# Kernel tuning notes

Measured on AMD Instinct MI355X. Metric: run time of the kernel, lower is better.

The kernel has to match this reference:

```python
import jax, jax.numpy as jnp
from jax import lax
import numpy as np

D_MODEL = 1024
BATCH = 32
SEQ = 256
DEPTH = 2
DEC_BATCH = 2
DEC_SEQ = 4096
PAST_LEN = 512

GRID_W = 64
N_EVEN = (DEPTH + 1) // 2
N_ODD = DEPTH // 2
FN_GROUPS = 4
FN_CH = D_MODEL // 2 // FN_GROUPS
FN_WIDTH = FN_GROUPS * FN_CH
NA_HEADS = 8
NA_HEAD_DIM = D_MODEL // 2 // NA_HEADS
NA_WIDTH = NA_HEADS * NA_HEAD_DIM
WIN_R = 8
WIN_C = 16
Q_BLOCK = 128
EVEN_IN = 2 * FN_WIDTH + 4 * NA_WIDTH
RW_HEAD_DIM = 64
RW_HEADS = D_MODEL // RW_HEAD_DIM
DECAY_LORA = 64
AAA_LORA = 64
GATE_LORA = 128
N_LERP = 6
DECAY_SCALE = 0.606531
ALPHA = (2 * DEPTH) ** 0.25
BETA = (8 * DEPTH) ** -0.25
LN_EPS = 1e-6
GN_EPS = 64e-5
NEG_INF = -1e30


def layer_norm(x, g=None, b=None, eps=LN_EPS):
    xf = x.astype(jnp.float32)
    mu = xf.mean(-1, keepdims=True)
    var = jnp.square(xf - mu).mean(-1, keepdims=True)
    y = (xf - mu) * lax.rsqrt(var + eps)
    if g is not None:
        y = y * g.astype(jnp.float32) + b.astype(jnp.float32)
    return y.astype(x.dtype)


def modulation(cvec, w, b):
    m = jax.nn.silu(cvec) @ w + b
    shift, scale, gate = jnp.split(m[:, None, :], 3, axis=-1)
    return shift, scale, gate


def fourier_mix(a):
    B, L, _ = a.shape
    af = a.reshape(B, L, FN_GROUPS, FN_CH).astype(jnp.float32)
    f = jnp.fft.fft2(af, axes=(1, 3), norm='ortho').real
    return f.astype(a.dtype)


def ctx_attention(q, k, v):
    B, S, H, d = q.shape
    nb = S // Q_BLOCK
    qb = jnp.moveaxis(q.reshape(B, nb, Q_BLOCK, H, d), 1, 0)
    scale = d ** -0.5

    def block(qi):
        s = jnp.einsum('bqhd,bkhd->bhqk', qi, k).astype(jnp.float32) * scale
        p = jax.nn.softmax(s, axis=-1).astype(v.dtype)
        return jnp.einsum('bhqk,bkhd->bqhd', p, v)

    o = lax.map(block, qb)
    return jnp.moveaxis(o, 0, 1).reshape(B, S, H, d)


def neighbourhood_attention(q, k, v, k_ctx, v_ctx, rpb):
    B, L, H, d = q.shape
    rows = L // GRID_W
    wr = min(WIN_R, rows)
    r_q = jnp.arange(rows)
    row_idx = jnp.clip(r_q - wr // 2, 0, rows - wr)[:, None] + jnp.arange(wr)[None, :]
    c_q = jnp.arange(GRID_W)
    c_start = jnp.clip(c_q - WIN_C // 2, 0, GRID_W - WIN_C)
    col_in = (c_q[None, :] >= c_start[:, None]) & (c_q[None, :] < c_start[:, None] + WIN_C)
    dr = row_idx - r_q[:, None] + (WIN_R - 1)
    dc = jnp.clip(c_q[None, :] - c_q[:, None] + (WIN_C - 1), 0, 2 * WIN_C - 2)
    bias = rpb.astype(jnp.float32)[:, dr[:, None, :, None], dc[None, :, None, :]]
    bias = jnp.where(col_in[None, None, :, None, :], bias, NEG_INF)
    qg = q.reshape(B, rows, GRID_W, H, d)
    kg = k.reshape(B, rows, GRID_W, H, d)[:, row_idx]
    vg = v.reshape(B, rows, GRID_W, H, d)[:, row_idx]
    scale = d ** -0.5
    s_loc = jnp.einsum('brchd,brwkhd->bhrcwk', qg, kg).astype(jnp.float32) * scale + bias[None]
    s_ctx = jnp.einsum('brchd,bphd->bhrcp', qg, k_ctx).astype(jnp.float32) * scale
    n_loc = wr * GRID_W
    s = jnp.concatenate([s_loc.reshape(B, H, rows, GRID_W, n_loc), s_ctx], axis=-1)
    p = jax.nn.softmax(s, axis=-1).astype(v.dtype)
    p_loc = p[..., :n_loc].reshape(B, H, rows, GRID_W, wr, GRID_W)
    o = (jnp.einsum('bhrcwk,brwkhd->brchd', p_loc, vg)
         + jnp.einsum('bhrcp,bphd->brchd', p[..., n_loc:], v_ctx))
    return o.reshape(B, L, H, d)


def even_mixer(u, w_in, w_fnet, rpb, w_out, ctx_kv):
    B, L, _ = u.shape
    h = u @ w_in
    splits = np.cumsum([FN_WIDTH, FN_WIDTH, NA_WIDTH, NA_WIDTH, NA_WIDTH]).tolist()
    a, za, q, k, v, zb = jnp.split(h, splits, axis=-1)
    a = jnp.einsum('blgc,gce->blge', fourier_mix(a), w_fnet).reshape(B, L, FN_WIDTH) * jax.nn.silu(za)
    q = q.reshape(B, L, NA_HEADS, NA_HEAD_DIM)
    k = k.reshape(B, L, NA_HEADS, NA_HEAD_DIM)
    v = v.reshape(B, L, NA_HEADS, NA_HEAD_DIM)
    if ctx_kv is None:
        o = ctx_attention(q, k, v)
        kv = (k, v)
    else:
        o = neighbourhood_attention(q, k, v, ctx_kv[0], ctx_kv[1], rpb)
        kv = None
    o = o.reshape(B, L, NA_WIDTH) * jax.nn.silu(zb)
    return jnp.concatenate([a, o], axis=-1) @ w_out, kv


def rwkv_mixer(u, rw, init_state):
    B, L, D = u.shape
    H, N = RW_HEADS, RW_HEAD_DIM
    f32 = jnp.float32
    prev = jnp.pad(u, ((0, 0), (1, 0), (0, 0)))[:, :L]
    nxt = jnp.pad(u, ((0, 0), (0, 1), (0, 0)))[:, 1:]
    dx = 0.5 * (prev + nxt) - u
    xr, xw, xk, xv, xa, xg = [u + dx * rw['mu'][i] for i in range(N_LERP)]
    r = xr @ rw['w_rkvz'][0]
    k = xk @ rw['w_rkvz'][1]
    v = xv @ rw['w_rkvz'][2]
    z = u @ rw['w_rkvz'][3]
    wl = rw['w0'][:, None, None, :] + jnp.einsum(
        'eblr,erd->ebld', jnp.tanh(jnp.einsum('bld,edr->eblr', xw, rw['w1'])), rw['w2'])
    decay = jnp.exp(-DECAY_SCALE * jax.nn.sigmoid(wl.astype(f32)))
    a = jax.nn.sigmoid((rw['a0'][:, None, None, :] + jnp.einsum(
        'eblr,erd->ebld', jnp.einsum('bld,edr->eblr', xa, rw['a1']), rw['a2'])).astype(f32))
    g = jax.nn.sigmoid(xg @ rw['g1']) @ rw['g2']
    kf = k.astype(f32)
    rf = r.astype(f32)
    vf = v.astype(f32)

    def heads(t):
        return t.reshape(t.shape[:-1] + (H, N))

    kk = heads(kf * rw['k_k'].astype(f32))
    kk = kk * lax.rsqrt(jnp.sum(kk * kk, axis=-1, keepdims=True) + 1e-12)
    kd = kf[None] * (1.0 + (a - 1.0) * rw['k_a'].astype(f32))

    def both(t):
        return jnp.moveaxis(jnp.stack([t, jnp.flip(t, 1)]), 2, 0)

    def per_dir(t):
        return jnp.moveaxis(jnp.stack([t[0], jnp.flip(t[1], 1)]), 2, 0)

    xs = (both(heads(rf)), per_dir(heads(decay)), per_dir(heads(kd)),
          both(heads(vf)), both(kk), per_dir(heads(a)))

    def step(S, inp):
        r_t, w_t, k_t, v_t, kk_t, a_t = inp
        sa = jnp.einsum('ebhvk,ebhk->ebhv', S, kk_t)
        S = (S * w_t[..., None, :] - sa[..., None] * (kk_t * a_t)[..., None, :]
             + v_t[..., None] * k_t[..., None, :])
        return S, jnp.einsum('ebhvk,ebhk->ebhv', S, r_t)

    if init_state is None:
        S0 = jnp.zeros((2, B, H, N, N), f32)
    else:
        S0 = init_state.astype(f32)
    S_fin, y = lax.scan(step, S0, xs)
    y = jnp.moveaxis(y[:, 0] + jnp.flip(y[:, 1], 0), 0, 1)
    mu = y.mean(-1, keepdims=True)
    var = jnp.square(y - mu).mean(-1, keepdims=True)
    yn = (y - mu) * lax.rsqrt(var + GN_EPS)
    yn = yn * heads(rw['lnx_g'].astype(f32)) + heads(rw['lnx_b'].astype(f32))
    bonus = jnp.sum(heads(rf) * heads(kd.mean(0)) * rw['r_k'].astype(f32), axis=-1, keepdims=True) * heads(vf)
    o = (yn + bonus).reshape(B, L, D).astype(u.dtype) * g * jax.nn.silu(z)
    return o @ rw['w_out'], S_fin


def setup_inputs(seed: int = 0) -> dict:
    key = jax.random.key(seed)
    ks = iter(jax.random.split(key, 40))
    f32 = jnp.float32

    def nrm(shape, std):
        return std * jax.random.normal(next(ks), shape, f32)

    D = D_MODEL
    return {
        'x_prompt': nrm((BATCH, SEQ, D), 1.0),
        'x_sample': nrm((DEC_BATCH, DEC_SEQ, D), 1.0),
        'cache_k': nrm((DEC_BATCH, N_EVEN, PAST_LEN, NA_HEADS, NA_HEAD_DIM), 1.0),
        'cache_v': nrm((DEC_BATCH, N_EVEN, PAST_LEN, NA_HEADS, NA_HEAD_DIM), 1.0),
        'state_rwkv': nrm((DEC_BATCH, N_ODD, 2, RW_HEADS, RW_HEAD_DIM, RW_HEAD_DIM), 0.5),
        'c': nrm((DEC_BATCH, D), 1.0),
        'c_ctx': nrm((D,), 1.0),
        'ada_w': nrm((DEPTH, D, 3 * D), 0.1 * D ** -0.5),
        'ada_b': nrm((DEPTH, 3 * D), 0.01),
        'post_ln_g': 1.0 + nrm((DEPTH, D), 0.01),
        'post_ln_b': nrm((DEPTH, D), 0.01),
        'ev_w_in': nrm((N_EVEN, D, EVEN_IN), D ** -0.5),
        'ev_w_fnet': nrm((N_EVEN, FN_GROUPS, FN_CH, FN_CH), FN_CH ** -0.5),
        'ev_rpb': nrm((N_EVEN, NA_HEADS, 2 * WIN_R - 1, 2 * WIN_C - 1), 0.1),
        'ev_w_out': nrm((N_EVEN, FN_WIDTH + NA_WIDTH, D), BETA * (FN_WIDTH + NA_WIDTH) ** -0.5),
        'rw_mu': jax.random.uniform(next(ks), (N_ODD, N_LERP, D), f32),
        'rw_w_rkvz': nrm((N_ODD, 4, D, D), D ** -0.5),
        'rw_w0': nrm((N_ODD, 2, D), 0.5),
        'rw_w1': nrm((N_ODD, 2, D, DECAY_LORA), D ** -0.5),
        'rw_w2': nrm((N_ODD, 2, DECAY_LORA, D), 0.5 * DECAY_LORA ** -0.5),
        'rw_a0': nrm((N_ODD, 2, D), 0.5),
        'rw_a1': nrm((N_ODD, 2, D, AAA_LORA), D ** -0.5),
        'rw_a2': nrm((N_ODD, 2, AAA_LORA, D), 0.5 * AAA_LORA ** -0.5),
        'rw_g1': nrm((N_ODD, D, GATE_LORA), D ** -0.5),
        'rw_g2': nrm((N_ODD, GATE_LORA, D), GATE_LORA ** -0.5),
        'rw_k_k': 1.0 + nrm((N_ODD, D), 0.1),
        'rw_k_a': 1.0 + nrm((N_ODD, D), 0.1),
        'rw_r_k': nrm((N_ODD, RW_HEADS, RW_HEAD_DIM), 0.1),
        'rw_lnx_g': 1.0 + nrm((N_ODD, D), 0.01),
        'rw_lnx_b': nrm((N_ODD, D), 0.01),
        'rw_w_out': nrm((N_ODD, D, D), BETA * D ** -0.5),
    }


def reference(x_prompt, x_sample, cache_k, cache_v, state_rwkv, c, c_ctx,
              ada_w, ada_b, post_ln_g, post_ln_b,
              ev_w_in, ev_w_fnet, ev_rpb, ev_w_out,
              rw_mu, rw_w_rkvz, rw_w0, rw_w1, rw_w2, rw_a0, rw_a1, rw_a2,
              rw_g1, rw_g2, rw_k_k, rw_k_a, rw_r_k, rw_lnx_g, rw_lnx_b, rw_w_out):

    def rw_params(i):
        return dict(mu=rw_mu[i], w_rkvz=rw_w_rkvz[i], w0=rw_w0[i], w1=rw_w1[i], w2=rw_w2[i],
                    a0=rw_a0[i], a1=rw_a1[i], a2=rw_a2[i], g1=rw_g1[i], g2=rw_g2[i],
                    k_k=rw_k_k[i], k_a=rw_k_a[i], r_k=rw_r_k[i], lnx_g=rw_lnx_g[i],
                    lnx_b=rw_lnx_b[i], w_out=rw_w_out[i])

    def sublayer(l, x, cvec, ctx):
        shift, scale, gate = modulation(cvec, ada_w[l], ada_b[l])
        u = layer_norm(x) * (1 + scale) + shift
        i = l // 2
        if l % 2 == 0:
            out, st = even_mixer(u, ev_w_in[i], ev_w_fnet[i], ev_rpb[i], ev_w_out[i], ctx)
        else:
            out, st = rwkv_mixer(u, rw_params(i), ctx)
        x = layer_norm(ALPHA * x + (1 + gate) * out, post_ln_g[l], post_ln_b[l])
        return x, st

    x = x_prompt
    ks_, vs_, ss_ = [], [], []
    for l in range(DEPTH):
        x, st = sublayer(l, x, c_ctx[None, :], None)
        if l % 2 == 0:
            ks_.append(st[0])
            vs_.append(st[1])
        else:
            ss_.append(jnp.moveaxis(st, 0, 1))
    y_prompt = x
    new_k = jnp.stack(ks_, axis=1)
    new_v = jnp.stack(vs_, axis=1)
    new_state = jnp.stack(ss_, axis=1)

    x = x_sample
    for l in range(DEPTH):
        i = l // 2
        if l % 2 == 0:
            ctx = (cache_k[:, i], cache_v[:, i])
        else:
            ctx = jnp.moveaxis(state_rwkv[:, i], 1, 0)
        x, _ = sublayer(l, x, c, ctx)
    y_sample = x

# ... rest of the reference not shown
```

## Files before the change

kernel.hip:

```cpp
#include <hip/hip_runtime.h>
#include <hip/hip_cooperative_groups.h>
#include <stdint.h>
#include <cstdio>
#include <cstring>
namespace cg = cooperative_groups;

#ifndef FUSED
#define FUSED 1
#endif

typedef unsigned short u16;
typedef __attribute__((ext_vector_type(8))) __bf16 b16x8;
typedef __attribute__((ext_vector_type(16))) float f32x16;
typedef __attribute__((ext_vector_type(4))) unsigned u32x4;
typedef __attribute__((ext_vector_type(2))) unsigned u32x2;
#define DEV __device__ __forceinline__

constexpr int T_CTX = 8192;
constexpr float ALPHA_DN = 1.41421356237f;
constexpr float LOG2E = 1.44269504089f;
constexpr size_t MiB = 1u << 20;
constexpr size_t OFF_MODS = 0, OFF_BAR = 512 * 1024, OFF_BSUM = 1 * MiB;
constexpr size_t OFF_FSMP = 2 * MiB, OFF_U = 66 * MiB, OFF_ABUF = 98 * MiB, OFF_Q = 114 * MiB, OFF_K = 130 * MiB;
constexpr size_t OFF_VTC = 146 * MiB, OFF_VTS = 154 * MiB, OFF_GBUF = 162 * MiB, OFF_BTC = 194 * MiB, OFF_BTS = 210 * MiB;
constexpr size_t OFF_WINT = 226 * MiB, OFF_WOUTT = 232 * MiB, OFF_MCAT = 234 * MiB, OFF_FCTX = 234 * MiB + 256 * 1024;
constexpr size_t OFF_CK = 234 * MiB + 512 * 1024, OFF_CVT = 235 * MiB + 512 * 1024;
constexpr size_t OFF_RKVZT = 237 * MiB, OFF_RWOUTT = 245 * MiB, OFF_W1T = 247 * MiB, OFF_A1T = OFF_W1T + 256 * 1024,
                 OFF_G1T = OFF_W1T + 512 * 1024, OFF_W2T = OFF_W1T + 768 * 1024, OFF_A2T = 248 * MiB,
                 OFF_G2T = 248 * MiB + 256 * 1024, OFF_HW = 248 * MiB + 512 * 1024;
constexpr size_t OFF_U1 = 2 * MiB, OFF_R = 34 * MiB, OFF_K2 = 66 * MiB, OFF_V2 = 98 * MiB, OFF_SZ = 130 * MiB,
                 OFF_YSUM = 162 * MiB, OFF_HA = 226 * MiB, OFF_HG = 230 * MiB;
constexpr size_t OFF_BFOLD = 98 * MiB;
constexpr size_t OFF_Y0B = 98 * MiB, OFF_Y1B = 34 * MiB;
constexpr size_t OFF_DX = 162 * MiB;
constexpr size_t OFF_SEGP = 2 * MiB, OFF_SEGQ = 6 * MiB, OFF_SEGZ = 14 * MiB;
constexpr size_t OUT_NK = 16777216, OUT_NV = 20971520, OUT_ST = 25165824;

constexpr int NTJ = 33;
struct TJob { const float* src; u16* dst; int lds, ldd, tk, tn, start, pad; };

struct Params {
  const float *x_prompt, *x_sample, *cache_k, *cache_v, *state_rwkv, *c, *c_ctx;
  const float *ada_w, *ada_b, *post_g, *post_b, *w_in, *w_fnet, *rpb, *w_out;
  const float *mu, *rkvz, *w0, *w1, *w2, *a0, *a1, *a2, *g1, *g2, *k_k, *k_a, *r_k, *lnx_g, *lnx_b, *rw_out;
  float* out; char* ws;
  int phase_lo, phase_hi, ntr, pad;
  TJob tj[NTJ];
};

typedef __attribute__((ext_vector_type(2))) __bf16 bf16x2_t;
typedef __attribute__((ext_vector_type(2))) float f32x2_t;
DEV unsigned pack2(float a, float b) {
  f32x2_t f = {a, b};
  bf16x2_t r = __builtin_convertvector(f, bf16x2_t);
  return *(unsigned*)&r;
}
DEV u16 f2bf(float f) { return (u16)(pack2(f, 0.f) & 0xffffu); }
DEV float bflo(unsigned w) { return __uint_as_float(w << 16); }
DEV float bfhi(unsigned w) { return __uint_as_float(w & 0xffff0000u); }
DEV float rcp_f(float x) { return __builtin_amdgcn_rcpf(x); }
DEV float sigm(float x) { return rcp_f(1.f + __expf(-x)); }
DEV float silu(float x) { return x * rcp_f(1.f + __expf(-x)); }
DEV float tanh_f(float x) { return 1.f - 2.f * rcp_f(__expf(2.f * x) + 1.f); }
DEV b16x8 ld16(const u16* p) { uint4 v = *(const uint4*)p; return *(b16x8*)&v; }
DEV b16x8 asb(uint4 v) { return *(b16x8*)&v; }
template <int CTRL> DEV float dpp_add(float x) {
  return x + __int_as_float(__builtin_amdgcn_update_dpp(0, __float_as_int(x), CTRL, 0xf, 0xf, true));
}
DEV float allsum8(float x) {
  x = dpp_add<0xB1>(x); x = dpp_add<0x4E>(x); x = dpp_add<0x141>(x);
  return x;
}
DEV float wave_sum(float x) {
  x = dpp_add<0xB1>(x); x = dpp_add<0x4E>(x); x = dpp_add<0x141>(x); x = dpp_add<0x140>(x);
  x += __shfl_xor(x, 16); x += __shfl_xor(x, 32);
  return x;
}
DEV float allsum16(float x) {
  x = dpp_add<0xB1>(x); x = dpp_add<0x4E>(x); x = dpp_add<0x124>(x); x = dpp_add<0x128>(x);
  return x;
}
DEV void lds_barrier() { asm volatile("s_waitcnt lgkmcnt(0)\n\ts_barrier" ::: "memory"); }
DEV int mv_of(int token) { return token < T_CTX ? 0 : 1 + ((token - T_CTX) >> 12); }

template <bool LERP, class EP>
DEV void gemm_tile(const u16* __restrict__ A, int lda, const float* __restrict__ mu, int m0,
                   const u16* __restrict__ B, int ldb, int K, EP ep, char* smem) {
  u16(*sA)[72] = (u16(*)[72])smem;
  u16(*sB)[72] = (u16(*)[72])(smem + 128 * 72 * 2);
  int tid = threadIdx.x;
  asm volatile("" : "+v"(tid));
  const int lane = tid & 63, wave = tid >> 6, wm = wave >> 1, wn = wave & 1;
  const int lr = tid >> 3, lk = (tid & 7) * 8;
  f32x16 acc[2][2];
#pragma unroll
  for (int i = 0; i < 2; i++)
#pragma unroll
    for (int j = 0; j < 2; j++)
#pragma unroll
      for (int r = 0; r < 16; r++) acc[i][j][r] = 0.f;
  u32x4 ra0[4], rb0[4], rp0[4], ra1[4], rb1[4], rp1[4];
  float4 mu00, mu01, mu10, mu11;
  const u16* DXp = nullptr;
  if constexpr (LERP) DXp = (const u16*)(A) + (OFF_DX - OFF_U1) / 2;
#define GLOAD(K0, RA, RB, RP, M0, M1)                                                     \
  {                                                                                       \
    _Pragma("unroll") for (int i = 0; i < 4; i++) {                                       \
      int r = lr + 32 * i;                                                                \
      if constexpr (LERP) {                                                               \
        RA[i] = *(const u32x4*)(A + (size_t)(m0 + r) * lda + (K0) + lk);                  \
        RP[i] = *(const u32x4*)(DXp + (size_t)(m0 + r) * lda + (K0) + lk);                \
      } else {                                                                            \
        RA[i] = *(const u32x4*)(A + (size_t)r * lda + (K0) + lk);                         \
      }                                                                                   \
      RB[i] = *(const u32x4*)(B + (size_t)r * ldb + (K0) + lk);                           \
    }                                                                                     \
    if constexpr (LERP) {                                                                 \
      M0 = *(const float4*)(mu + (K0) + lk);                                              \
      M1 = *(const float4*)(mu + (K0) + lk + 4);                                          \
    }                                                                                     \
  }
#define GSTORE(RA, RB, RP, M0, M1)                                                        \
  {                                                                                       \
    _Pragma("unroll") for (int i = 0; i < 4; i++) {                                       \
      int r = lr + 32 * i;                                                                \
      u32x4 av = RA[i];                                                                   \
      if constexpr (LERP) {                                                               \
        unsigned cu[4] = {RA[i].x, RA[i].y, RA[i].z, RA[i].w};                            \
        unsigned du[4] = {RP[i].x, RP[i].y, RP[i].z, RP[i].w};                            \
        float m[8] = {M0.x, M0.y, M0.z, M0.w, M1.x, M1.y, M1.z, M1.w};                    \
        unsigned o[4];                                                                    \
        _Pragma("unroll") for (int q = 0; q < 4; q++) {                                   \
          const f32x2_t u2 = {bflo(cu[q]), bfhi(cu[q])}, d2 = {bflo(du[q]), bfhi(du[q])}, m2 = {m[2 * q], m[2 * q + 1]}; \
          const f32x2_t x2 = u2 + d2 * m2;                                \
          const bf16x2_t xb = __builtin_convertvector(x2, bf16x2_t);                      \
          o[q] = *(const unsigned*)&xb;                                                   \
        }                                                                                 \
        av = u32x4{o[0], o[1], o[2], o[3]};                                               \
      }                                                                                   \
      *(u32x4*)&sA[r][lk] = av;                                                           \
      *(u32x4*)&sB[r][lk] = RB[i];                                                        \
    }                                                                                     \
  }
#define GCOMPUTE()                                                                        \
  {                                                                                       \
    _Pragma("unroll") for (int ks = 0; ks < 4; ks++) {                                    \
      b16x8 af[2], bf[2];                                                                 \
      _Pragma("unroll") for (int i = 0; i < 2; i++) {                                     \
        af[i] = *(const b16x8*)&sA[wm * 64 + i * 32 + (lane & 31)][ks * 16 + (lane >> 5) * 8]; \
        bf[i] = *(const b16x8*)&sB[wn * 64 + i * 32 + (lane & 31)][ks * 16 + (lane >> 5) * 8]; \
      }                                                                                   \
      _Pragma("unroll") for (int i = 0; i < 2; i++)                                       \
        _Pragma("unroll") for (int j = 0; j < 2; j++)                                     \
          acc[i][j] = __builtin_amdgcn_mfma_f32_32x32x16_bf16(af[i], bf[j], acc[i][j], 0, 0, 0); \
    }                                                                                     \
  }
  GLOAD(0, ra0, rb0, rp0, mu00, mu01);
  GLOAD(64, ra1, rb1, rp1, mu10, mu11);
#pragma unroll 1
  for (int k0 = 0; k0 < K; k0 += 128) {
    __syncthreads();
    GSTORE(ra0, rb0, rp0, mu00, mu01);
    __syncthreads();
    if (k0 + 128 < K) GLOAD(k0 + 128, ra0, rb0, rp0, mu00, mu01);
    GCOMPUTE();
    __syncthreads();
    GSTORE(ra1, rb1, rp1, mu10, mu11);
    __syncthreads();
    if (k0 + 192 < K) GLOAD(k0 + 192, ra1, rb1, rp1, mu10, mu11);
    GCOMPUTE();
  }
#undef GLOAD
#undef GSTORE
#undef GCOMPUTE
  __syncthreads();
  int tide = tid;
  asm volatile("" : "+v"(tide));
  const int lane_e = tide & 63, wv_e = tide >> 6, wm_e = wv_e >> 1, wn_e = wv_e & 1;
  u16* stg = (u16*)smem + wv_e * (64 * 72);
#pragma unroll
  for (int i = 0; i < 2; i++)
#pragma unroll
    for (int j = 0; j < 2; j++)
#pragma unroll
      for (int q = 0; q < 4; q++) {
        const int r = i * 32 + q * 8 + (lane_e >> 5) * 4, c = j * 32 + (lane_e & 31);
        const float v0 = acc[i][j][q * 4 + 0], v1 = acc[i][j][q * 4 + 1], v2 = acc[i][j][q * 4 + 2], v3 = acc[i][j][q * 4 + 3];
        ep.direct(wm_e * 64 + r, wn_e * 64 + c, v0, v1, v2, v3);
        if constexpr (EP::TRANS) {
          *(uint2*)(stg + c * 72 + r) = make_uint2(pack2(ep.act(v0), ep.act(v1)), pack2(ep.act(v2), ep.act(v3)));
        } else {
          const unsigned p01 = pack2(ep.act(v0), ep.act(v1)), p23 = pack2(ep.act(v2), ep.act(v3));
          stg[(r + 0) * 72 + c] = (u16)(p01 & 0xffffu); stg[(r + 1) * 72 + c] = (u16)(p01 >> 16);
          stg[(r + 2) * 72 + c] = (u16)(p23 & 0xffffu); stg[(r + 3) * 72 + c] = (u16)(p23 >> 16);
        }
      }
#pragma unroll
  for (int n = 0; n < 8; n++) {
    const int id = lane_e + 64 * n, rr = id >> 3, cc = (id & 7) * 8;
    const u32x4 v = *(const u32x4*)(stg + rr * 72 + cc);
    if constexpr (EP::TRANS) ep.store(wn_e * 64 + rr, wm_e * 64 + cc, v);
    else ep.store(wm_e * 64 + rr, wn_e * 64 + cc, v);
  }
}

template <int ACT> struct EpStore {
  static constexpr bool TRANS = false;
  u16* dst; int ld; float scale;
  DEV float act(float x) const {
    if (ACT == 1) return silu(x);
    if (ACT == 2) return tanh_f(x);
    if (ACT == 3) return sigm(x);
    if (ACT == 4) return x * scale;
    return x;
  }
  DEV void direct(int, int, float, float, float, float) const {}
  DEV void store(int R, int C, u32x4 v) const { *(u32x4*)(dst + (size_t)R * ld + C) = v; }
};
struct EpNull {
  static constexpr bool TRANS = false;
  DEV float act(float x) const { return x; }
  DEV void direct(int, int, float, float, float, float) const {}
  DEV void store(int, int, u32x4) const {}
};
struct EpKeep {
  static constexpr bool TRANS = false;
  u16* dst; int ld; float* f32dst; int ldf;
  DEV float act(float x) const { return x; }
  DEV void direct(int r, int c, float v0, float v1, float v2, float v3) const {
    if (f32dst) {
      f32dst[(size_t)(r + 0) * ldf + c] = v0; f32dst[(size_t)(r + 1) * ldf + c] = v1;
      f32dst[(size_t)(r + 2) * ldf + c] = v2; f32dst[(size_t)(r + 3) * ldf + c] = v3;
    }
  }
  DEV void store(int R, int C, u32x4 v) const { *(u32x4*)(dst + (size_t)R * ld + C) = v; }
};
struct EpTrans {
  static constexpr bool TRANS = true;
  u16* dst; size_t ldt; float* f32dst; int ldf;
  DEV float act(float x) const { return x; }
  DEV void direct(int r, int c, float v0, float v1, float v2, float v3) const {
    if (f32dst) {
      f32dst[(size_t)(r + 0) * ldf + c] = v0; f32dst[(size_t)(r + 1) * ldf + c] = v1;
      f32dst[(size_t)(r + 2) * ldf + c] = v2; f32dst[(size_t)(r + 3) * ldf + c] = v3;
    }
  }
  DEV void store(int Rc, int Cr, u32x4 v) const { *(u32x4*)(dst + (size_t)Rc * ldt + Cr) = v; }
};
struct EpGate {
  static constexpr bool TRANS = false;
  u16* dst; const u16* gate; int ld;
  DEV float act(float x) const { return x; }
  DEV void direct(int, int, float, float, float, float) const {}
  DEV void store(int R, int C, u32x4 v) const {
    const size_t o = (size_t)R * ld + C;
    const u32x4 g = *(const u32x4*)(gate + o);
    u32x4 r;
    r.x = pack2(bflo(v.x) * bflo(g.x), bfhi(v.x) * bfhi(g.x)); r.y = pack2(bflo(v.y) * bflo(g.y), bfhi(v.y) * bfhi(g.y));
    r.z = pack2(bflo(v.z) * bflo(g.z), bfhi(v.z) * bfhi(g.z)); r.w = pack2(bflo(v.w) * bflo(g.w), bfhi(v.w) * bfhi(g.w));
    *(u32x4*)(dst + o) = r;
  }
};
struct EpRes {
  static constexpr bool TRANS = false;
  u16* dst; const float* xsrc; const float* gate;
  DEV float act(float x) const { return x; }
  DEV void direct(int, int, float, float, float, float) const {}
  DEV void store(int R, int C, u32x4 v) const {
    const size_t o = (size_t)R * 1024 + C;
    const float4 x0 = *(const float4*)(xsrc + o), x1 = *(const float4*)(xsrc + o + 4);
    const float4 g0 = *(const float4*)(gate + C), g1 = *(const float4*)(gate + C + 4);
    u32x4 r;
    r.x = pack2(ALPHA_DN * x0.x + (1.f + g0.x) * bflo(v.x), ALPHA_DN * x0.y + (1.f + g0.y) * bfhi(v.x));
    r.y = pack2(ALPHA_DN * x0.z + (1.f + g0.z) * bflo(v.y), ALPHA_DN * x0.w + (1.f + g0.w) * bfhi(v.y));
    r.z = pack2(ALPHA_DN * x1.x + (1.f + g1.x) * bflo(v.z), ALPHA_DN * x1.y + (1.f + g1.y) * bfhi(v.z));
    r.w = pack2(ALPHA_DN * x1.z + (1.f + g1.z) * bflo(v.w), ALPHA_DN * x1.w + (1.f + g1.w) * bfhi(v.w));
    *(u32x4*)(dst + o) = r;
  }
};

DEV void p0_prep(const Params& p, char* smem) {
  const int tid = threadIdx.x;
  const int njobs = 192 + p.ntr;
  for (int job = blockIdx.x; job < njobs; job += gridDim.x) {
    __syncthreads();
    if (job < 192) {
      float* sc = (float*)smem;
      float* red = sc + 3072;
      for (int i = tid; i < 3072; i += 256) {
        int m = i >> 10, k = i & 1023;
        float cv = m == 0 ? p.c_ctx[k] : p.c[(m - 1) * 1024 + k];
        sc[i] = silu(cv);
      }
      __syncthreads();
      int l = job / 96, col = (job % 96) * 32 + (tid & 31), ks = tid >> 5;
      const float* w = p.ada_w + (size_t)l * 1024 * 3072 + col;
      float a0 = 0, a1 = 0, a2 = 0;
#pragma unroll 8
      for (int k = ks * 128; k < ks * 128 + 128; k++) {
        float wv = w[(size_t)k * 3072];
        a0 += sc[k] * wv; a1 += sc[1024 + k] * wv; a2 += sc[2048 + k] * wv;
      }
      red[(ks * 32 + (tid & 31)) * 3 + 0] = a0; red[(ks * 32 + (tid & 31)) * 3 + 1] = a1; red[(ks * 32 + (tid & 31)) * 3 + 2] = a2;
      __syncthreads();
      if (tid < 96) {
        int cl = tid & 31, m = tid >> 5;
        float s = 0;
        for (int q = 0; q < 8; q++) s += red[(q * 32 + cl) * 3 + m];
        int cc = (job % 96) * 32 + cl;
        ((float*)(p.ws + OFF_MODS))[(l * 3 + m) * 3072 + cc] = s + p.ada_b[l * 3072 + cc];
      }
    } else {
      int tj = job - 192, e = 0;
      while (e + 1 < NTJ && p.tj[e + 1].start <= tj) e++;
      const TJob J = p.tj[e];
      int lt = tj - J.start, tkk = lt / J.tn, tnn = lt % J.tn;
      float(*tile)[65] = (float(*)[65])smem;
      const float* src = J.src + (size_t)(tkk * 64) * J.lds + tnn * 64;
#pragma unroll
      for (int i = 0; i < 4; i++) {
        int kk = (tid >> 4) + 16 * i, nn = (tid & 15) * 4;
        float4 v = *(const float4*)(src + (size_t)kk * J.lds + nn);
        tile[kk][nn] = v.x; tile[kk][nn + 1] = v.y; tile[kk][nn + 2] = v.z; tile[kk][nn + 3] = v.w;
      }
      __syncthreads();
      u16* dst = J.dst + (size_t)(tnn * 64) * J.ldd + tkk * 64;
#pragma unroll
      for (int i = 0; i < 2; i++) {
        int nn = (tid >> 3) + 32 * i, kk = (tid & 7) * 8;
        uint4 o;
        o.x = pack2(tile[kk][nn], tile[kk + 1][nn]); o.y = pack2(tile[kk + 2][nn], tile[kk + 3][nn]);
        o.z = pack2(tile[kk + 4][nn], tile[kk + 5][nn]); o.w = pack2(tile[kk + 6][nn], tile[kk + 7][nn]);
        *(uint4*)(dst + (size_t)nn * J.ldd + kk) = o;
      }
    }
  }
  const size_t gt = (size_t)blockIdx.x * 256 + tid, gs = (size_t)gridDim.x * 256;
  {
    u16* ck = (u16*)(p.ws + OFF_CK);
    for (size_t i = gt; i < 65536; i += gs) {
      float4 a = *(const float4*)(p.cache_k + i * 8), b = *(const float4*)(p.cache_k + i * 8 + 4);
      *(uint4*)(ck + i * 8) = make_uint4(pack2(a.x, a.y), pack2(a.z, a.w), pack2(b.x, b.y), pack2(b.z, b.w));
    }
  }
  {
    u16* fs = (u16*)(p.ws + OFF_FSMP);
    const float sc = 0.001381067932f;
    for (size_t i = gt; i < 2097152; i += gs) {
      int lp = (int)(i >> 9), j0 = (int)(i & 511) * 8;
      unsigned o[4];
#pragma unroll
      for (int q = 0; q < 4; q++) {
        float v[2];
#pragma unroll
        for (int z = 0; z < 2; z++) {
          int j = j0 + 2 * q + z;
          bool cs = j <= 2048;
          int ph = (lp * (cs ? j : j - 2048)) & 4095;
          float ang = (float)ph * (6.283185307179586f / 4096.f);
          v[z] = (cs ? __cosf(ang) : -__sinf(ang)) * sc;
        }
        o[q] = pack2(v[0], v[1]);
      }
      *(uint4*)(fs + i * 8) = make_uint4(o[0], o[1], o[2], o[3]);
    }
    u16* fc = (u16*)(p.ws + OFF_FCTX);
    const float sc2 = 0.005524271728f;
    for (size_t i = gt; i < 16384; i += gs) {
      int lp = (int)(i >> 6), j0 = (int)(i & 63) * 8;
      unsigned o[4];
#pragma unroll
      for (int q = 0; q < 4; q++) {
        float v[2];
#pragma unroll
        for (int z = 0; z < 2; z++) {
          int j = j0 + 2 * q + z;
          int ph = (lp * (j & 255)) & 255;
          float ang = (float)ph * (6.283185307179586f / 256.f);
          v[z] = (j < 256 ? __cosf(ang) : -__sinf(ang)) * sc2;
        }
        o[q] = pack2(v[0], v[1]);
      }
      *(uint4*)(fc + i * 8) = make_uint4(o[0], o[1], o[2], o[3]);
    }
  }
  {
    u16* mc = (u16*)(p.ws + OFF_MCAT);
    for (size_t i = gt; i < 131072; i += gs) {
      int c = (int)(i & 127), ep = (int)((i >> 7) & 255), g = (int)(i >> 15);
      const float* wf = p.w_fnet + (size_t)g * 16384 + (ep & 127);
      float s = 0;
      for (int cp = 0; cp < 128; cp++) {
        float ang = (float)((c * cp) & 127) * (6.283185307179586f / 128.f);
        float tw = ep < 128 ? __cosf(ang) : __sinf(ang);
        s += tw * wf[cp * 128];
      }
      mc[i] = f2bf(s);
    }
  }
}

DEV void ln_stats(const float4 (&x)[4], float& mean, float& rstd) {
  float s = 0;
#pragma unroll
  for (int i = 0; i < 4; i++) s += x[i].x + x[i].y + x[i].z + x[i].w;
  mean = wave_sum(s) * (1.f / 1024.f);
  float q = 0;
#pragma unroll
  for (int i = 0; i < 4; i++) {
    float a = x[i].x - mean, b = x[i].y - mean, c = x[i].z - mean, d = x[i].w - mean;
    q += a * a + b * b + c * c + d * d;
  }
  rstd = rsqrtf(wave_sum(q) * (1.f / 1024.f) + 1e-6f);
}

template <int MODE> DEV void ln_phase(const Params& p) {
  const int lane = threadIdx.x & 63;
  const int gw = blockIdx.x * 4 + (threadIdx.x >> 6), nw = gridDim.x * 4;
  const float* mods = (const float*)(p.ws + OFF_MODS);
  typedef __attribute__((ext_vector_type(4))) float f32x4v;
  f32x4v xn[4];
  u32x2 wn[4];
  auto fetch = [&](int row) {
    if (MODE == 0) {
      const float* src = row < T_CTX ? p.x_prompt + (size_t)row * 1024 : p.x_sample + (size_t)(row - T_CTX) * 1024;
#pragma unroll
      for (int i = 0; i < 4; i++) xn[i] = *(const f32x4v*)(src + lane * 4 + 256 * i);
    } else {
      const u16* sb = (const u16*)(p.ws + (MODE == 1 ? OFF_Y0B : OFF_Y1B)) + (size_t)row * 1024;
#pragma unroll
      for (int i = 0; i < 4; i++) wn[i] = *(const u32x2*)(sb + lane * 4 + 256 * i);
    }
  };
  if (gw < 16384) fetch(gw);
  for (int row = gw; row < 16384; row += nw) {
    float4 x[4];
#pragma unroll
    for (int i = 0; i < 4; i++) {
      if (MODE == 0) x[i] = make_float4(xn[i].x, xn[i].y, xn[i].z, xn[i].w);
      else x[i] = make_float4(bflo(wn[i].x), bfhi(wn[i].x), bflo(wn[i].y), bfhi(wn[i].y));
    }
    if (row + nw < 16384) fetch(row + nw);
    float mean, rstd;
    ln_stats(x, mean, rstd);
    if (MODE >= 1) {
      const float* g = p.post_g + (MODE == 1 ? 0 : 1024);
      const float* b = p.post_b + (MODE == 1 ? 0 : 1024);
      float* dst = p.out + (size_t)row * 1024;
#pragma unroll
      for (int i = 0; i < 4; i++) {
        float4 gv = *(const float4*)(g + lane * 4 + 256 * i), bv = *(const float4*)(b + lane * 4 + 256 * i);
        x[i].x = (x[i].x - mean) * rstd * gv.x + bv.x; x[i].y = (x[i].y - mean) * rstd * gv.y + bv.y;
        x[i].z = (x[i].z - mean) * rstd * gv.z + bv.z; x[i].w = (x[i].w - mean) * rstd * gv.w + bv.w;
        *(float4*)(dst + lane * 4 + 256 * i) = x[i];
      }
      if (MODE == 2) continue;
      ln_stats(x, mean, rstd);
    }
    const float* md = mods + ((MODE == 0 ? 0 : 3) + mv_of(row)) * 3072;
    u16* ud = (u16*)(p.ws + (MODE == 0 ? OFF_U : OFF_U1)) + (size_t)row * 1024;
#pragma unroll
    for (int i = 0; i < 4; i++) {
      int k = lane * 4 + 256 * i;
      float4 sh = *(const float4*)(md + k), sc = *(const float4*)(md + 1024 + k);
      float a = (x[i].x - mean) * rstd * (1.f + sc.x) + sh.x, b = (x[i].y - mean) * rstd * (1.f + sc.y) + sh.y;
      float c = (x[i].z - mean) * rstd * (1.f + sc.z) + sh.z, d = (x[i].w - mean) * rstd * (1.f + sc.w) + sh.w;
      *(uint2*)(ud + k) = make_uint2(pack2(a, b), pack2(c, d));
    }
  }
}

DEV void p2_gemm1(const Params& p, char* smem) {
  const u16* U = (const u16*)(p.ws + OFF_U);
// ... 558 lines not shown
      float s = 0.f;
#pragma unroll
      for (int j = 0; j < 16; j++) s += sT11[i * 17 + j] * sNN[j * 33 + 16 + q];
      sWm[i * 17 + q] = s;
      TT[i * 40 + 16 + q] = 0;
    }
    lds_barrier();
    {
      const int i = tl >> 4, q = tl & 15;
      float s = 0.f;
#pragma unroll
      for (int j = 0; j < 16; j++) s += sWm[i * 17 + j] * sT22[j * 17 + q];
      TT[(16 + q) * 40 + i] = f2bf(s);
    }
    lds_barrier();
    if (chainw) {
      const int vrow = rb * 32 + qi;
      b16x8 zb0 = pack8<0>(z0), zb1 = pack8<8>(z0), zb2 = pack8<0>(z1), zb3 = pack8<8>(z1);
      b16x8 vt0 = swz_norm(VT, vrow, 0, hh), vt1 = swz_norm(VT, vrow, 1, hh);
      f32x16 x;
#pragma unroll
      for (int r = 0; r < 16; r++) x[r] = 0.f;
      x = MFMA32(lds_perm(AT, 72, qi, 0, hh), zb0, x);
      x = MFMA32(lds_perm(AT, 72, qi, 1, hh), zb1, x);
      x = MFMA32(lds_perm(AT, 72, qi, 2, hh), zb2, x);
      x = MFMA32(lds_perm(AT, 72, qi, 3, hh), zb3, x);
      if (useV) {
        x = MFMA32(lds_norm(MkaT, 40, qi, 0, hh), vt0, x);
        x = MFMA32(lds_norm(MkaT, 40, qi, 1, hh), vt1, x);
      }
      f32x16 y;
#pragma unroll
      for (int r = 0; r < 16; r++) y[r] = 0.f;
      if (!pq) {
        y = MFMA32(lds_perm(RT, 72, qi, 0, hh), zb0, y);
        y = MFMA32(lds_perm(RT, 72, qi, 1, hh), zb1, y);
        y = MFMA32(lds_perm(RT, 72, qi, 2, hh), zb2, y);
        y = MFMA32(lds_perm(RT, 72, qi, 3, hh), zb3, y);
        y = MFMA32(lds_norm(MkrT, 40, qi, 0, hh), vt0, y);
        y = MFMA32(lds_norm(MkrT, 40, qi, 1, hh), vt1, y);
      }
#pragma unroll
      for (int q = 0; q < 4; q++) {
        float4 g0 = *(const float4*)(gC + 8 * q + 4 * hh), g1 = *(const float4*)(gC + 32 + 8 * q + 4 * hh);
        z0[4 * q] *= g0.x; z0[4 * q + 1] *= g0.y; z0[4 * q + 2] *= g0.z; z0[4 * q + 3] *= g0.w;
        z1[4 * q] *= g1.x; z1[4 * q + 1] *= g1.y; z1[4 * q + 2] *= g1.z; z1[4 * q + 3] *= g1.w;
      }
      if (useV) {
        z0 = MFMA32(swz_norm(KH, qi, 0, hh), vt0, z0);
        z0 = MFMA32(swz_norm(KH, qi, 1, hh), vt1, z0);
        z1 = MFMA32(swz_norm(KH, 32 + qi, 0, hh), vt0, z1);
        z1 = MFMA32(swz_norm(KH, 32 + qi, 1, hh), vt1, z1);
      }
      b16x8 xb0 = pack8<0>(x), xb1 = pack8<8>(x);
      f32x16 u;
#pragma unroll
      for (int r = 0; r < 16; r++) u[r] = 0.f;
      u = MFMA32(lds_perm(TT, 40, qi, 0, hh), xb0, u);
      u = MFMA32(lds_perm(TT, 40, qi, 1, hh), xb1, u);
      b16x8 ub0 = pack8<0>(u), ub1 = pack8<8>(u);
      z0 = MFMA32(swz_perm(BH, qi, 0, hh), ub0, z0);
      z0 = MFMA32(swz_perm(BH, qi, 1, hh), ub1, z0);
      z1 = MFMA32(swz_perm(BH, 32 + qi, 0, hh), ub0, z1);
      z1 = MFMA32(swz_perm(BH, 32 + qi, 1, hh), ub1, z1);
      if (!pq) {
        y = MFMA32(lds_perm(MbrT, 40, qi, 0, hh), ub0, y);
        y = MFMA32(lds_perm(MbrT, 40, qi, 1, hh), ub1, y);
#pragma unroll
        for (int r = 0; r < 16; r++) {
          const int st = (r & 3) + 8 * (r >> 2) + 4 * hh;
          const int tok = tok0 + (e ? 31 - st : st);
          atomicAdd(Ysum + (size_t)tok * 1024 + hd * 64 + vrow, y[r]);
        }
      }
    }
  }
  {
    const int qi = tid & 31, hh = (tid >> 5) & 1;
    if (pq) {
      if (wave < 2) {
#pragma unroll
        for (int r = 0; r < 16; r++) {
          const int k = (r & 3) + 8 * (r >> 2) + 4 * hh;
          J.pout[k * 64 + rb * 32 + qi] = f2bf(z0[r]);
          J.pout[(k + 32) * 64 + rb * 32 + qi] = f2bf(z1[r]);
        }
      } else {
#pragma unroll
        for (int q = 0; q < 4; q++) {
          float* sp = J.qout + (size_t)(rb * 32 + qi) * 64 + 8 * q + 4 * hh;
          *(float4*)sp = make_float4(z0[4 * q], z0[4 * q + 1], z0[4 * q + 2], z0[4 * q + 3]);
          *(float4*)(sp + 32) = make_float4(z1[4 * q], z1[4 * q + 1], z1[4 * q + 2], z1[4 * q + 3]);
        }
      }
    } else if (J.zout && wave < 2) {
#pragma unroll
      for (int q = 0; q < 4; q++) {
        float* sp = J.zout + (size_t)(wave * 32 + qi) * 64 + 8 * q + 4 * hh;
        *(float4*)sp = make_float4(z0[4 * q], z0[4 * q + 1], z0[4 * q + 2], z0[4 * q + 3]);
        *(float4*)(sp + 32) = make_float4(z1[4 * q], z1[4 * q + 1], z1[4 * q + 2], z1[4 * q + 3]);
      }
    }
  }
  __syncthreads();
}

DEV void scan_combine(const Params& p, int seq) {
  const int tid = threadIdx.x, wave = tid >> 6, qi = tid & 31, hh = (tid >> 5) & 1;
  if (wave >= 2) return;
  const int e = seq >> 5, b = (seq >> 4) & 1, hd = seq & 15;
  const float* zin = p.state_rwkv + ((size_t)(b * 2 + e) * 16 + hd) * 4096;
  f32x16 z0, z1;
#pragma unroll
  for (int q = 0; q < 4; q++) {
    const float* sp = zin + (size_t)(wave * 32 + qi) * 64 + 8 * q + 4 * hh;
    float4 v0 = *(const float4*)sp, v1 = *(const float4*)(sp + 32);
    z0[4 * q] = v0.x; z0[4 * q + 1] = v0.y; z0[4 * q + 2] = v0.z; z0[4 * q + 3] = v0.w;
    z1[4 * q] = v1.x; z1[4 * q + 1] = v1.y; z1[4 * q + 2] = v1.z; z1[4 * q + 3] = v1.w;
  }
#pragma unroll 1
  for (int g = 0; g < 7; g++) {
    const u16* P = (const u16*)(p.ws + OFF_SEGP) + (size_t)(seq * 7 + g) * 4096;
    const float* Q = (const float*)(p.ws + OFF_SEGQ) + (size_t)(seq * 7 + g) * 4096;
    b16x8 zb[4] = {pack8<0>(z0), pack8<8>(z0), pack8<0>(z1), pack8<8>(z1)};
    f32x16 n0, n1;
#pragma unroll
    for (int q = 0; q < 4; q++) {
      const float* sp = Q + (size_t)(wave * 32 + qi) * 64 + 8 * q + 4 * hh;
      float4 v0 = *(const float4*)sp, v1 = *(const float4*)(sp + 32);
      n0[4 * q] = v0.x; n0[4 * q + 1] = v0.y; n0[4 * q + 2] = v0.z; n0[4 * q + 3] = v0.w;
      n1[4 * q] = v1.x; n1[4 * q + 1] = v1.y; n1[4 * q + 2] = v1.z; n1[4 * q + 3] = v1.w;
    }
#pragma unroll
    for (int s = 0; s < 4; s++) {
      const u16* r0 = P + (size_t)qi * 64 + 16 * s + 4 * hh;
      const u16* r1 = P + (size_t)(32 + qi) * 64 + 16 * s + 4 * hh;
      uint2 a = *(const uint2*)r0, c = *(const uint2*)(r0 + 8), d = *(const uint2*)r1, f = *(const uint2*)(r1 + 8);
      u32x4 fa = {a.x, a.y, c.x, c.y}, fb = {d.x, d.y, f.x, f.y};
      n0 = MFMA32(*(b16x8*)&fa, zb[s], n0);
      n1 = MFMA32(*(b16x8*)&fb, zb[s], n1);
    }
    z0 = n0; z1 = n1;
    float* zs = (float*)(p.ws + OFF_SEGZ) + (size_t)(seq * 7 + g) * 4096;
#pragma unroll
    for (int q = 0; q < 4; q++) {
      float* sp = zs + (size_t)(wave * 32 + qi) * 64 + 8 * q + 4 * hh;
      *(float4*)sp = make_float4(z0[4 * q], z0[4 * q + 1], z0[4 * q + 2], z0[4 * q + 3]);
      *(float4*)(sp + 32) = make_float4(z1[4 * q], z1[4 * q + 1], z1[4 * q + 2], z1[4 * q + 3]);
    }
  }
}

DEV ScanJob ctx_job(const Params& p, int v) {
  ScanJob J;
  J.e = v >> 9; J.b = (v >> 4) & 31; J.hd = v & 15; J.tb = J.b * 256; J.L = 256; J.step0 = 0; J.nch = 8; J.pq = 0;
  J.zin = nullptr; J.zout = p.out + OUT_ST + ((size_t)(J.b * 2 + J.e) * 16 + J.hd) * 4096; J.pout = nullptr; J.qout = nullptr;
  J.ncomb = 0; J.seq = 0;
  return J;
}
DEV ScanJob smp_job(const Params& p, int seq, int g, int pq) {
  ScanJob J;
  J.e = seq >> 5; J.b = (seq >> 4) & 1; J.hd = seq & 15; J.tb = T_CTX + J.b * 4096; J.L = 4096; J.step0 = g * 512; J.nch = 16; J.pq = pq;
  J.zin = p.state_rwkv + ((size_t)(J.b * 2 + J.e) * 16 + J.hd) * 4096;
  J.ncomb = pq ? 0 : g; J.seq = seq;
  J.zout = nullptr;
  J.pout = (u16*)(p.ws + OFF_SEGP) + (size_t)(seq * 7 + g) * 4096;
  J.qout = (float*)(p.ws + OFF_SEGQ) + (size_t)(seq * 7 + g) * 4096;
  return J;
}

DEV void p8a_scan(const Params& p, char* smem) {
  if (blockIdx.x < 448) {
    for (int j = blockIdx.x; j < 448; j += 448) scan_job(p, smp_job(p, j / 7, j % 7, 1), smem);
  } else {
    {
      float4* ys = (float4*)(p.ws + OFF_YSUM);
      float4* bs = (float4*)(p.ws + OFF_BSUM);
      const size_t gt = (size_t)(blockIdx.x - 448) * 256 + threadIdx.x, gs = (size_t)(gridDim.x - 448) * 256;
      for (size_t i = gt; i < 4194304; i += gs) ys[i] = make_float4(0, 0, 0, 0);
      for (size_t i = gt; i < 65536; i += gs) bs[i] = make_float4(0, 0, 0, 0);
    }
    for (int q = blockIdx.x - 448; q < 1024; q += gridDim.x - 448) {
      int mt = q >> 3, nt = q & 7, m0 = mt * 128, n0 = nt * 128;
      u16* sz = (u16*)(p.ws + OFF_SZ) + (size_t)m0 * 1024 + n0;
      gemm_tile<false>((const u16*)(p.ws + OFF_HG) + (size_t)m0 * 128, 128, nullptr, m0, (const u16*)(p.ws + OFF_G2T) + (size_t)n0 * 128, 128, 128,
                       EpGate{sz, sz, 1024}, smem);
    }
  }
}
DEV void p8b_scan(const Params& p, char* smem) {
  if (blockIdx.x < 64) scan_combine(p, blockIdx.x);
}
DEV void p8c_scan(const Params& p, char* smem) {
  for (int j = blockIdx.x; j < 512 + 1024; j += gridDim.x) {
    if (j < 512) scan_job(p, smp_job(p, j >> 3, j & 7, 0), smem);
    else scan_job(p, ctx_job(p, j - 512), smem);
  }
}

DEV void p9_post(const Params& p) {
  const int lane = threadIdx.x & 63;
  const int gw = blockIdx.x * 4 + (threadIdx.x >> 6), nw = gridDim.x * 4;
  const float* Ysum = (const float*)(p.ws + OFF_YSUM);
  const float* Bsum = (const float*)(p.ws + OFF_BSUM);
  for (int row = gw; row < 16384; row += nw) {
    const size_t o = (size_t)row * 1024 + lane * 16;
    float y[16];
#pragma unroll
    for (int i = 0; i < 4; i++) { float4 v = *(const float4*)(Ysum + o + 4 * i); y[4 * i] = v.x; y[4 * i + 1] = v.y; y[4 * i + 2] = v.z; y[4 * i + 3] = v.w; }
    float s = 0;
#pragma unroll
    for (int i = 0; i < 16; i++) s += y[i];
    s += __shfl_xor(s, 1); s += __shfl_xor(s, 2);
    float mean = s * (1.f / 64.f), q = 0;
#pragma unroll
    for (int i = 0; i < 16; i++) { float d = y[i] - mean; q += d * d; }
    q += __shfl_xor(q, 1); q += __shfl_xor(q, 2);
    float rstd = rsqrtf(q * (1.f / 64.f) + 64e-5f);
    float bon = Bsum[(size_t)row * 16 + (lane >> 2)];
    u16* O = (u16*)(p.ws + OFF_U1) + o;
    const u16* V = (const u16*)(p.ws + OFF_V2) + o;
    const u16* Z = (const u16*)(p.ws + OFF_SZ) + o;
#pragma unroll
    for (int hlf = 0; hlf < 2; hlf++) {
      uint4 vq = *(const uint4*)(V + 8 * hlf), zq = *(const uint4*)(Z + 8 * hlf);
      const unsigned vu[4] = {vq.x, vq.y, vq.z, vq.w}, zu[4] = {zq.x, zq.y, zq.z, zq.w};
      unsigned ow[4];
#pragma unroll
      for (int w = 0; w < 4; w++) {
        int c = lane * 16 + hlf * 8 + 2 * w;
        float y0 = (y[hlf * 8 + 2 * w] - mean) * rstd * p.lnx_g[c] + p.lnx_b[c] + bon * bflo(vu[w]);
        float y1 = (y[hlf * 8 + 2 * w + 1] - mean) * rstd * p.lnx_g[c + 1] + p.lnx_b[c + 1] + bon * bfhi(vu[w]);
        ow[w] = pack2(y0 * bflo(zu[w]), y1 * bfhi(zu[w]));
      }
      *(uint4*)(O + 8 * hlf) = make_uint4(ow[0], ow[1], ow[2], ow[3]);
    }
  }
}


#define XB_TMO 128
#define XB_XCNT(j) (256 + 64 * (j))
#define XB_XSUB(j) (1280 + 64 * (j))
#define XB_XGEN(j) (2304 + 64 * (j))
#define XB_TOP 3328
#define XB_TOPGEN 3392
#define XCD_BAR_WORDS 3456
#define XB_SPIN_CAP (1u << 22)
#define LAS __attribute__((address_space(3)))
DEV unsigned xb_ld(unsigned* p) { return __hip_atomic_load(p, __ATOMIC_RELAXED, __HIP_MEMORY_SCOPE_AGENT); }
DEV unsigned xb_add(unsigned* p, unsigned v) { return __hip_atomic_fetch_add(p, v, __ATOMIC_RELAXED, __HIP_MEMORY_SCOPE_AGENT); }
DEV unsigned xb_xcc_id() { return (unsigned)__builtin_amdgcn_s_getreg((3 << 11) | 20) & 0xFu; }
#define XB_SPIN(cond, bar) do { unsigned _sp = 0; while (cond) { __builtin_amdgcn_s_sleep(4); \
    if ((++_sp & 255u) == 0u) { if (xb_ld(&(bar)[XB_TMO])) break; if (_sp > XB_SPIN_CAP) { atomicAdd(&(bar)[XB_TMO], 1u); break; } } } } while (0)
struct XcdBarrier { unsigned* bar; unsigned x; volatile LAS unsigned* st; };
DEV XcdBarrier xcd_barrier_post(unsigned* bar, volatile LAS unsigned* st) {
  XcdBarrier b; b.bar = bar; b.x = xb_xcc_id(); b.st = st;
  if (threadIdx.x == 0) (void)xb_add(&bar[XB_XCNT(b.x)], 1u);
  return b;
}
DEV void xcd_barrier_complete(unsigned* bar, unsigned x, unsigned& nloc, unsigned& nx) {
  const unsigned G = gridDim.x * gridDim.y * gridDim.z;
  unsigned sum, cnt, mine, sp = 0u;
  for (;;) {
    sum = 0u; cnt = 0u; mine = 0u;
#pragma unroll
    for (unsigned j = 0; j < 16; ++j) { const unsigned c = xb_ld(&bar[XB_XCNT(j)]); sum += c; cnt += (c > 0u) ? 1u : 0u; mine = (j == x) ? c : mine; }
    if (sum == G) break;
    __builtin_amdgcn_s_sleep(1);
    if ((++sp & 255u) == 0u) { if (xb_ld(&bar[XB_TMO])) break; if (sp > XB_SPIN_CAP) { atomicAdd(&bar[XB_TMO], 1u); break; } }
  }
  nloc = mine > 0u ? mine : 1u; nx = cnt > 0u ? cnt : 1u;
}
DEV void xcd_barrier(const XcdBarrier& b) {
  asm volatile("s_waitcnt vmcnt(0)" ::: "memory");
  __syncthreads();
  if (threadIdx.x == 0) {
    unsigned* bar = b.bar;
    __builtin_amdgcn_s_waitcnt(0);
    unsigned nloc = b.st[0], nx = b.st[1];
    if (nloc == 0u) { xcd_barrier_complete(bar, b.x, nloc, nx); b.st[0] = nloc; b.st[1] = nx; }
    const unsigned old = xb_add(&bar[XB_XSUB(b.x)], 1u);
    const unsigned gen = old / nloc;
    if (old + 1u == (gen + 1u) * nloc) {
      __builtin_amdgcn_fence(__ATOMIC_RELEASE, "agent");
      asm volatile("s_waitcnt vmcnt(0)" ::: "memory");
      const unsigned og = xb_add(&bar[XB_TOP], 1u);
      const unsigned tg = og / nx;
      if (og + 1u == (tg + 1u) * nx) xb_add(&bar[XB_TOPGEN], 1u);
      else XB_SPIN(xb_ld(&bar[XB_TOPGEN]) == tg, bar);
      __builtin_amdgcn_fence(__ATOMIC_ACQUIRE, "agent");
      xb_add(&bar[XB_XGEN(b.x)], 1u);
      asm volatile("s_waitcnt vmcnt(0)" ::: "memory");
    } else {
      XB_SPIN(xb_ld(&bar[XB_XGEN(b.x)]) == gen, bar);
      __builtin_amdgcn_fence(__ATOMIC_ACQUIRE, "agent");
      asm volatile("s_waitcnt vmcnt(0)" ::: "memory");
    }
  }
  __syncthreads();
}

__global__ void __launch_bounds__(256, 2) fwd_kernel(Params p) {
  __shared__ __attribute__((aligned(16))) char smem[61888];
#if FUSED
  __shared__ unsigned xb_st[4];
  if (threadIdx.x < 4) xb_st[threadIdx.x] = 0u;
  __syncthreads();
  const XcdBarrier xb = xcd_barrier_post((unsigned*)(p.ws + OFF_BAR), (volatile LAS unsigned*)xb_st);
  if (p.phase_hi > 1000) cg::this_grid().sync();
#define SYNC() xcd_barrier(xb)
#else
#define SYNC()
#endif
#define PH(n, call) if (p.phase_lo <= n && n <= p.phase_hi) { call; if (n < p.phase_hi) { SYNC(); } }
  PH(0, p0_prep(p, smem))
  PH(1, ln_phase<0>(p))
  PH(2, p2_gemm1(p, smem))
  PH(3, p3_mix(p, smem))
  PH(4, p3b_fold(p))
  PH(5, p4_fnet(p, smem))
  PH(6, p_outproj<0>(p, smem))
  PH(7, ln_phase<1>(p))
  PH(8, p6b_dx(p))
  PH(9, p7_rwkv_proj(p, smem))
  PH(10, p8a_scan(p, smem))
  PH(11, p8c_scan(p, smem))
  PH(12, p9_post(p))
  PH(13, p_outproj<1>(p, smem))
  PH(14, ln_phase<2>(p))
}

extern "C" void kernel_launch(void* const* d_in, const int* in_sizes, int n_in, void* d_out, int out_size, void* d_ws,
                              size_t ws_size, hipStream_t stream) {
  Params p;
  memset(&p, 0, sizeof(p));
  const float* const* in = (const float* const*)d_in;
  p.x_prompt = in[0]; p.x_sample = in[1]; p.cache_k = in[2]; p.cache_v = in[3]; p.state_rwkv = in[4]; p.c = in[5]; p.c_ctx = in[6];
  p.ada_w = in[7]; p.ada_b = in[8]; p.post_g = in[9]; p.post_b = in[10]; p.w_in = in[11]; p.w_fnet = in[12]; p.rpb = in[13]; p.w_out = in[14];
  p.mu = in[15]; p.rkvz = in[16]; p.w0 = in[17]; p.w1 = in[18]; p.w2 = in[19]; p.a0 = in[20]; p.a1 = in[21]; p.a2 = in[22];
  p.g1 = in[23]; p.g2 = in[24]; p.k_k = in[25]; p.k_a = in[26]; p.r_k = in[27]; p.lnx_g = in[28]; p.lnx_b = in[29]; p.rw_out = in[30];
  p.out = (float*)d_out; p.ws = (char*)d_ws;
  char* ws = (char*)d_ws;
  int n = 0, start = 0;
  auto add = [&](const float* src, size_t dstoff, int lds, int ldd, int tk, int tn) {
    p.tj[n].src = src; p.tj[n].dst = (u16*)(ws + dstoff); p.tj[n].lds = lds; p.tj[n].ldd = ldd; p.tj[n].tk = tk; p.tj[n].tn = tn;
    p.tj[n].start = start; p.tj[n].pad = 0; start += tk * tn; n++;
  };
  add(p.w_in, OFF_WINT, 3072, 1024, 16, 48);
  add(p.w_out, OFF_WOUTT, 1024, 1024, 16, 16);
  for (int i = 0; i < 4; i++) add(p.rkvz + (size_t)i * 1048576, OFF_RKVZT + (size_t)i * 2097152, 1024, 1024, 16, 16);
  add(p.rw_out, OFF_RWOUTT, 1024, 1024, 16, 16);
  for (int e = 0; e < 2; e++) add(p.w1 + e * 65536, OFF_W1T + (size_t)e * 64 * 1024 * 2, 64, 1024, 16, 1);
  for (int e = 0; e < 2; e++) add(p.a1 + e * 65536, OFF_A1T + (size_t)e * 64 * 1024 * 2, 64, 1024, 16, 1);
  add(p.g1, OFF_G1T, 128, 1024, 16, 2);
  for (int e = 0; e < 2; e++) add(p.w2 + e * 65536, OFF_W2T + (size_t)e * 65536 * 2, 1024, 64, 1, 16);
  for (int e = 0; e < 2; e++) add(p.a2 + e * 65536, OFF_A2T + (size_t)e * 65536 * 2, 1024, 64, 1, 16);
  add(p.g2, OFF_G2T, 1024, 128, 2, 16);
  for (int b = 0; b < 2; b++)
    for (int h = 0; h < 8; h++) add(p.cache_v + (size_t)b * 262144 + h * 64, OFF_CVT + (size_t)(b * 8 + h) * 64 * 512 * 2, 512, 512, 8, 1);
  p.ntr = start;

  static int grid_blocks = 0;
  if (!grid_blocks) {
    int dev = 0, cus = 0, per_cu = 0;
    (void)hipGetDevice(&dev);
    (void)hipDeviceGetAttribute(&cus, hipDeviceAttributeMultiprocessorCount, dev);
    (void)hipOccupancyMaxActiveBlocksPerMultiprocessor(&per_cu, fwd_kernel, 256, 0);
    if (per_cu > 2) per_cu = 2;
    if (per_cu < 1) per_cu = 1;
    grid_blocks = cus * per_cu;
  }
#if FUSED
  p.phase_lo = 0; p.phase_hi = 14;
  void* args[] = {&p};
  (void)hipMemsetAsync((char*)d_ws + OFF_BAR, 0, 16384, stream);
  hipError_t e = hipLaunchCooperativeKernel((void*)fwd_kernel, dim3(grid_blocks), dim3(256), args, 0, stream);
  if (e != hipSuccess) fprintf(stderr, "cooperative launch failed: %s (grid %d)\n", hipGetErrorString(e), grid_blocks);
#else
#ifndef PROBE_SEQ
#define PROBE_SEQ 0,1,2,3,4,5,6,7,8,9,10,11,12,13,14
#endif
  const int seq[] = {PROBE_SEQ};
  for (int i = 0; i < (int)(sizeof(seq) / sizeof(int)); i++) {
    p.phase_lo = seq[i]; p.phase_hi = seq[i];
    fwd_kernel<<<grid_blocks, 256, 0, stream>>>(p);
  }
#endif
}
```

Baseline: 1.340 ms.

## Double-buffer LDS tiles in gemm_tile to halve barriers per K step

```diff
diff --git a/kernel.hip b/kernel.hip
--- a/kernel.hip
+++ b/kernel.hip
@@ -86,8 +86,10 @@
 template <bool LERP, class EP>
 DEV void gemm_tile(const u16* __restrict__ A, int lda, const float* __restrict__ mu, int m0,
                    const u16* __restrict__ B, int ldb, int K, EP ep, char* smem) {
-  u16(*sA)[72] = (u16(*)[72])smem;
-  u16(*sB)[72] = (u16(*)[72])(smem + 128 * 72 * 2);
+  u16(*sA0)[72] = (u16(*)[72])smem;
+  u16(*sB0)[72] = (u16(*)[72])(smem + 18432);
+  u16(*sA1)[72] = (u16(*)[72])(smem + 36864);
+  u16(*sB1)[72] = (u16(*)[72])(smem + 36864 + 18432);
   int tid = threadIdx.x;
   asm volatile("" : "+v"(tid));
   const int lane = tid & 63, wave = tid >> 6, wm = wave >> 1, wn = wave & 1;
@@ -120,7 +122,7 @@
       M1 = *(const float4*)(mu + (K0) + lk + 4);                                          \
     }                                                                                     \
   }
-#define GSTORE(RA, RB, RP, M0, M1)                                                        \
+#define GSTORE(RA, RB, RP, M0, M1, sA, sB)                                                     \
   {                                                                                       \
     _Pragma("unroll") for (int i = 0; i < 4; i++) {                                       \
       int r = lr + 32 * i;                                                                \
@@ -130,19 +132,15 @@
         unsigned du[4] = {RP[i].x, RP[i].y, RP[i].z, RP[i].w};                            \
         float m[8] = {M0.x, M0.y, M0.z, M0.w, M1.x, M1.y, M1.z, M1.w};                    \
         unsigned o[4];                                                                    \
-        _Pragma("unroll") for (int q = 0; q < 4; q++) {                                   \
-          const f32x2_t u2 = {bflo(cu[q]), bfhi(cu[q])}, d2 = {bflo(du[q]), bfhi(du[q])}, m2 = {m[2 * q], m[2 * q + 1]}; \
-          const f32x2_t x2 = u2 + d2 * m2;                                \
-          const bf16x2_t xb = __builtin_convertvector(x2, bf16x2_t);                      \
-          o[q] = *(const unsigned*)&xb;                                                   \
-        }                                                                                 \
+        _Pragma("unroll") for (int q = 0; q < 4; q++)                                     \
+          o[q] = pack2(bflo(cu[q]) + bflo(du[q]) * m[2 * q], bfhi(cu[q]) + bfhi(du[q]) * m[2 * q + 1]); \
         av = u32x4{o[0], o[1], o[2], o[3]};                                               \
       }                                                                                   \
       *(u32x4*)&sA[r][lk] = av;                                                           \
       *(u32x4*)&sB[r][lk] = RB[i];                                                        \
     }                                                                                     \
   }
-#define GCOMPUTE()                                                                        \
+#define GCOMPUTE(sA, sB)                                                                  \
   {                                                                                       \
     _Pragma("unroll") for (int ks = 0; ks < 4; ks++) {                                    \
       b16x8 af[2], bf[2];                                                                 \
@@ -157,18 +155,22 @@
   }
   GLOAD(0, ra0, rb0, rp0, mu00, mu01);
   GLOAD(64, ra1, rb1, rp1, mu10, mu11);
+  __syncthreads();
+  GSTORE(ra0, rb0, rp0, mu00, mu01, sA0, sB0);
+  if (128 < K) GLOAD(128, ra0, rb0, rp0, mu00, mu01);
+  __syncthreads();
 #pragma unroll 1
   for (int k0 = 0; k0 < K; k0 += 128) {
+    GSTORE(ra1, rb1, rp1, mu10, mu11, sA1, sB1);
+    if (k0 + 192 < K) GLOAD(k0 + 192, ra1, rb1, rp1, mu10, mu11);
+    GCOMPUTE(sA0, sB0);
     __syncthreads();
-    GSTORE(ra0, rb0, rp0, mu00, mu01);
+    if (k0 + 128 < K) {
+      GSTORE(ra0, rb0, rp0, mu00, mu01, sA0, sB0);
+      if (k0 + 256 < K) GLOAD(k0 + 256, ra0, rb0, rp0, mu00, mu01);
+    }
+    GCOMPUTE(sA1, sB1);
     __syncthreads();
-    if (k0 + 128 < K) GLOAD(k0 + 128, ra0, rb0, rp0, mu00, mu01);
-    GCOMPUTE();
-    __syncthreads();
-    GSTORE(ra1, rb1, rp1, mu10, mu11);
-    __syncthreads();
-    if (k0 + 192 < K) GLOAD(k0 + 192, ra1, rb1, rp1, mu10, mu11);
-    GCOMPUTE();
   }
 #undef GLOAD
 #undef GSTORE
@@ -1333,7 +1335,7 @@
 }
 
 __global__ void __launch_bounds__(256, 2) fwd_kernel(Params p) {
-  __shared__ __attribute__((aligned(16))) char smem[61888];
+  __shared__ __attribute__((aligned(16))) char smem[73728];
 #if FUSED
   __shared__ unsigned xb_st[4];
   if (threadIdx.x < 4) xb_st[threadIdx.x] = 0u;
```

New measurement: 1.334 ms. About the same (-0.5%).
